# Kernel tuning notes

Hardware: AMD Instinct MI355X
Metric: run time of the kernel (lower is better)

The kernel has to match this reference:

```python
import math
import jax, jax.numpy as jnp
from jax import lax
import numpy as np

D_MODEL = 1024
BATCH = 8
SEQ = 2048
DEPTH = 1

PLE_DIM = 256
Q_BLOCK = 128

NSA_HEADS = 8
NSA_GROUPS = 2
NSA_HPG = NSA_HEADS // NSA_GROUPS
HEAD_DIM = 64
CMP_BLOCK = 32
CMP_STRIDE = 16
CMP_HIDDEN = 256
SEL_BLOCK = 64
SEL_TOPK = 8
WINDOW = 512
SEL_FORCE = 1.0e4

DIFF_HEADS = 4
DIFF_DH = 64
DIFF_VDIM = 2 * DIFF_DH

PEER_HEADS = 8
PEER_NKEYS = 128
PEER_NEXPERTS = PEER_NKEYS * PEER_NKEYS
PEER_DKEY = 256
PEER_TOPK = 16
PEER_CHUNK = 128

NSA_WIDTH = NSA_HEADS * HEAD_DIM
NSA_KV = NSA_GROUPS * HEAD_DIM
DIFF_QK = DIFF_HEADS * DIFF_DH
DIFF_WIDTH = DIFF_HEADS * DIFF_VDIM
IN_SPLITS = (NSA_WIDTH, 6 * NSA_KV, 3 * NSA_HEADS, 2 * DIFF_QK, 2 * DIFF_QK, DIFF_WIDTH, D_MODEL, D_MODEL)
IN_COLS = NSA_WIDTH + 6 * NSA_KV + 3 * NSA_HEADS + 4 * DIFF_QK + DIFF_WIDTH + 2 * D_MODEL

DEEPNORM_ALPHA = (2.0 * DEPTH) ** 0.25
DEEPNORM_BETA = (8.0 * DEPTH) ** -0.25
NEG = -1.0e30


def alibi_slopes(n):
    return jnp.exp2(-8.0 * jnp.arange(1, n + 1, dtype=jnp.float32) / n)


def layer_norm(x, g, b, eps=1e-5):
    xf = x.astype(jnp.float32)
    mu = jnp.mean(xf, axis=-1, keepdims=True)
    var = jnp.mean(jnp.square(xf - mu), axis=-1, keepdims=True)
    return ((xf - mu) * lax.rsqrt(var + eps) * g.astype(jnp.float32) + b.astype(jnp.float32)).astype(x.dtype)


def masked_softmax(s, mask):
    s = jnp.where(mask, s, NEG)
    m = jnp.max(s, axis=-1, keepdims=True)
    e = jnp.where(mask, jnp.exp(s - m), 0.0)
    return e / jnp.maximum(jnp.sum(e, axis=-1, keepdims=True), 1e-30)


def compress_kv(kv, pos_emb, w1, w2):
    S = kv.shape[2]
    nc = (S - CMP_BLOCK) // CMP_STRIDE + 1
    idx = jnp.arange(nc)[:, None] * CMP_STRIDE + jnp.arange(CMP_BLOCK)[None, :]
    blocks = kv[:, :, idx] + pos_emb
    flat = blocks.reshape(blocks.shape[:3] + (CMP_BLOCK * HEAD_DIM,))
    return jax.nn.gelu(flat @ w1, approximate=False) @ w2


def cmp_to_sel_weights(nc, n_sel):
    c0 = jnp.arange(nc)[:, None] * CMP_STRIDE
    s0 = jnp.arange(n_sel)[None, :] * SEL_BLOCK
    ov = jnp.minimum(c0 + CMP_BLOCK, s0 + SEL_BLOCK) - jnp.maximum(c0, s0)
    return jnp.clip(ov, 0, None).astype(jnp.float32) / CMP_BLOCK


def token_mixers(h, w_in, cmp_pos_k, cmp_pos_v, cmp_k_w1, cmp_k_w2, cmp_v_w1, cmp_v_w2,
                 lam_q1, lam_k1, lam_q2, lam_k2, diff_norm_g, w_branch_nsa, w_branch_diff, w_out, layer_idx):
    B, S, _ = h.shape
    dt = h.dtype
    f32 = jnp.float32
    nq = S // Q_BLOCK
    proj = h @ w_in
    cuts = np.cumsum(IN_SPLITS)[:-1].tolist()
    q_n, kv_n, g_n, q_d, k_d, v_d, gate_a, gate_b = jnp.split(proj, cuts, axis=-1)

    q_n = q_n.reshape(B, S, NSA_GROUPS, NSA_HPG, HEAD_DIM).transpose(0, 2, 3, 1, 4) * (HEAD_DIM ** -0.5)
    kv_n = kv_n.reshape(B, S, 6, NSA_GROUPS, HEAD_DIM).transpose(2, 0, 3, 1, 4)
    k_c, v_c, k_s, v_s, k_w, v_w = [kv_n[j] for j in range(6)]
    kc = compress_kv(k_c, cmp_pos_k, cmp_k_w1, cmp_k_w2)
    vc = compress_kv(v_c, cmp_pos_v, cmp_v_w1, cmp_v_w2)
    nc = kc.shape[2]
    c_end = jnp.arange(nc) * CMP_STRIDE + (CMP_BLOCK - 1)
    n_sel = S // SEL_BLOCK
    k_sel = min(SEL_TOPK, n_sel)
    sel_w = cmp_to_sel_weights(nc, n_sel)
    ks_blk = k_s.reshape(B, NSA_GROUPS, n_sel, SEL_BLOCK, HEAD_DIM)
    vs_blk = v_s.reshape(B, NSA_GROUPS, n_sel, SEL_BLOCK, HEAD_DIM)
    kw_pad = jnp.pad(k_w, ((0, 0), (0, 0), (WINDOW, 0), (0, 0)))
    vw_pad = jnp.pad(v_w, ((0, 0), (0, 0), (WINDOW, 0), (0, 0)))
    gates_n = jax.nn.sigmoid(g_n.reshape(B, nq, Q_BLOCK, NSA_GROUPS, NSA_HPG, 3)).transpose(1, 0, 3, 4, 2, 5)
    slopes_n = alibi_slopes(NSA_HEADS).reshape(NSA_GROUPS, NSA_HPG)[None, :, :, None, None]
    q_n_blk = jnp.moveaxis(q_n.reshape(B, NSA_GROUPS, NSA_HPG, nq, Q_BLOCK, HEAD_DIM), 3, 0)
    bi = jnp.arange(B)[:, None, None, None]
    gi = jnp.arange(NSA_GROUPS)[None, :, None, None]

    q_d = q_d.reshape(B, S, 2, DIFF_HEADS, DIFF_DH) * (DIFF_DH ** -0.5)
    k_d = k_d.reshape(B, S, 2, DIFF_HEADS, DIFF_DH)
    q1_blk = jnp.moveaxis(q_d[:, :, 0].transpose(0, 2, 1, 3).reshape(B, DIFF_HEADS, nq, Q_BLOCK, DIFF_DH), 2, 0)
    q2_blk = jnp.moveaxis(q_d[:, :, 1].transpose(0, 2, 1, 3).reshape(B, DIFF_HEADS, nq, Q_BLOCK, DIFF_DH), 2, 0)
    k1 = k_d[:, :, 0].transpose(0, 2, 1, 3)
    k2 = k_d[:, :, 1].transpose(0, 2, 1, 3)
    v_d = v_d.reshape(B, S, DIFF_HEADS, DIFF_VDIM).transpose(0, 2, 1, 3)
    lam_init = 0.8 - 0.6 * math.exp(-0.3 * layer_idx)
    lam = (jnp.exp(jnp.sum(lam_q1.astype(f32) * lam_k1.astype(f32)))
           - jnp.exp(jnp.sum(lam_q2.astype(f32) * lam_k2.astype(f32))) + lam_init)
    slopes_d = alibi_slopes(DIFF_HEADS)[None, :, None, None]
    key_pos = jnp.arange(S)
    norm_g = diff_norm_g.astype(f32)

    def block(args):
        i, qn, gn, qa, qb = args
        t = i * Q_BLOCK + jnp.arange(Q_BLOCK)
        dist_c = (t[:, None] - c_end[None, :]).astype(f32)
        s = jnp.einsum('bghqd,bgcd->bghqc', qn, kc).astype(f32) - slopes_n * dist_c
        p_cmp = masked_softmax(s, dist_c >= 0)
        o_cmp = jnp.einsum('bghqc,bgcd->bghqd', p_cmp.astype(dt), vc)
        imp = jnp.einsum('bghqc,cj->bgqj', p_cmp, sel_w)
        jb = jnp.arange(n_sel)[None, :]
        cur = (t // SEL_BLOCK)[:, None]
        allowed = jb * SEL_BLOCK <= t[:, None]
        forced = (jb == 0) | (jb == cur) | (jb == cur - 1)
        score = jnp.where(forced, SEL_FORCE, jnp.where(allowed, imp, -SEL_FORCE))
        _, sel = lax.top_k(score, k_sel)
        L = k_sel * SEL_BLOCK
        ks = ks_blk[bi, gi, sel].reshape(B, NSA_GROUPS, Q_BLOCK, L, HEAD_DIM)
        vs = vs_blk[bi, gi, sel].reshape(B, NSA_GROUPS, Q_BLOCK, L, HEAD_DIM)
        pos = (sel[..., None] * SEL_BLOCK + jnp.arange(SEL_BLOCK)).reshape(B, NSA_GROUPS, Q_BLOCK, L)
        dist_s = (t[None, None, :, None] - pos).astype(f32)[:, :, None]
        s = jnp.einsum('bghqd,bgqld->bghql', qn, ks).astype(f32) - slopes_n * dist_s
        o_slc = jnp.einsum('bghql,bgqld->bghqd', masked_softmax(s, dist_s >= 0).astype(dt), vs)
        kw = lax.dynamic_slice_in_dim(kw_pad, i * Q_BLOCK, WINDOW + Q_BLOCK, axis=2)
        vw = lax.dynamic_slice_in_dim(vw_pad, i * Q_BLOCK, WINDOW + Q_BLOCK, axis=2)
        wpos = i * Q_BLOCK - WINDOW + jnp.arange(WINDOW + Q_BLOCK)
        dist_w = t[:, None] - wpos[None, :]
        mask_w = (dist_w >= 0) & (dist_w < WINDOW) & (wpos[None, :] >= 0)
        s = jnp.einsum('bghqd,bgld->bghql', qn, kw).astype(f32) - slopes_n * dist_w.astype(f32)
        o_win = jnp.einsum('bghql,bgld->bghqd', masked_softmax(s, mask_w).astype(dt), vw)
        o_nsa = gn[..., 0:1] * o_cmp + gn[..., 1:2] * o_slc + gn[..., 2:3] * o_win
        o_nsa = o_nsa.transpose(0, 3, 1, 2, 4).reshape(B, Q_BLOCK, NSA_WIDTH)
        dist_d = (t[:, None] - key_pos[None, :]).astype(f32)
        mask_d = dist_d >= 0
        bias = -slopes_d * dist_d
        a1 = masked_softmax(jnp.einsum('bhqd,bhkd->bhqk', qa, k1).astype(f32) + bias, mask_d)
        a2 = masked_softmax(jnp.einsum('bhqd,bhkd->bhqk', qb, k2).astype(f32) + bias, mask_d)
        o = jnp.einsum('bhqk,bhkv->bhqv', (a1 - lam * a2).astype(dt), v_d).astype(f32)
        o = o * lax.rsqrt(jnp.mean(o * o, axis=-1, keepdims=True) + 1e-5) * norm_g * (1.0 - lam_init)
        o_diff = o.astype(dt).transpose(0, 2, 1, 3).reshape(B, Q_BLOCK, DIFF_WIDTH)
        return o_nsa, o_diff

    o_nsa, o_diff = lax.map(block, (jnp.arange(nq), q_n_blk, gates_n, q1_blk, q2_blk))
    o_nsa = jnp.moveaxis(o_nsa, 0, 1).reshape(B, S, NSA_WIDTH)
    o_diff = jnp.moveaxis(o_diff, 0, 1).reshape(B, S, DIFF_WIDTH)
    merged = (jax.nn.sigmoid(gate_a) * (o_nsa @ w_branch_nsa)
              + jax.nn.sigmoid(gate_b) * (o_diff @ w_branch_diff))
    return merged @ w_out


def peer_ffn(h, wq, subkeys1, subkeys2, u_tab, v_tab):
    B, S, D = h.shape
    f32 = jnp.float32
    q = (h @ wq).reshape(B, S, PEER_HEADS, 2, PEER_DKEY // 2)
    s1 = jnp.einsum('bshc,kc->bshk', q[:, :, :, 0], subkeys1).astype(f32)
    s2 = jnp.einsum('bshc,kc->bshk', q[:, :, :, 1], subkeys2).astype(f32)
    v1, i1 = lax.top_k(s1, PEER_TOPK)
    v2, i2 = lax.top_k(s2, PEER_TOPK)
    cand = (v1[..., :, None] + v2[..., None, :]).reshape(B, S, PEER_HEADS, PEER_TOPK * PEER_TOPK)
    cid = (i1[..., :, None] * PEER_NKEYS + i2[..., None, :]).reshape(B, S, PEER_HEADS, PEER_TOPK * PEER_TOPK)
    sc, pick = lax.top_k(cand, PEER_TOPK)
    eid = jnp.take_along_axis(cid, pick, axis=-1)
    g = jax.nn.softmax(sc, axis=-1).astype(h.dtype)
    n_chunk = (B * S) // PEER_CHUNK
    xs = h.reshape(n_chunk, PEER_CHUNK, D)
    es = eid.reshape(n_chunk, PEER_CHUNK, PEER_HEADS, PEER_TOPK)
    gs = g.reshape(n_chunk, PEER_CHUNK, PEER_HEADS, PEER_TOPK)

    def chunk(args):
        xc, ec, gc = args
        u = u_tab[ec]
        v = v_tab[ec]
        a = jax.nn.gelu(jnp.einsum('cd,chkd->chk', xc, u), approximate=False)
        return jnp.einsum('chk,chkd->cd', gc * a, v)

    return lax.map(chunk, (xs, es, gs)).reshape(B, S, D)


def setup_inputs(seed: int = 0) -> dict:
    key = jax.random.key(seed)
    ks = jax.random.split(key, 32)
    f32 = jnp.float32
    L = DEPTH

# ... rest of the reference not shown
```

## Files before the change

### kernel.hip

```cpp
#include <hip/hip_runtime.h>
#include <hip/hip_cooperative_groups.h>
#include <cstdio>
#include <cstring>
namespace cg = cooperative_groups;

#ifndef PHASE_MASK
#define PHASE_MASK 0x7ff
#endif
#ifndef REPEAT_MASK
#define REPEAT_MASK 0
#endif
#ifndef PROBE_SEL
#define PROBE_SEL 3
#endif
#ifndef EXTRA_SYNCS
#define EXTRA_SYNCS 0
#endif
#ifndef MULTI_LAUNCH
#define MULTI_LAUNCH 0
#endif

#define DI __device__ __forceinline__
typedef short bf16x8 __attribute__((ext_vector_type(8)));
typedef short s16x4 __attribute__((ext_vector_type(4)));
typedef float f32x16 __attribute__((ext_vector_type(16)));
typedef float f32x4 __attribute__((ext_vector_type(4)));
typedef float f32x2 __attribute__((ext_vector_type(2)));
typedef unsigned u32x4 __attribute__((ext_vector_type(4)));
typedef unsigned u32x2 __attribute__((ext_vector_type(2)));
typedef __bf16 bf2_t __attribute__((ext_vector_type(2)));
typedef unsigned short bf16_t;

#define MFMA(a, b, c) __builtin_amdgcn_mfma_f32_32x32x16_bf16((a), (b), (c), 0, 0, 0)

constexpr int T = 16384, SEQ = 2048, DM = 1024;
constexpr int NTHR = 512;
constexpr int PJ = 2176;
constexpr int NPHASE = 11;
constexpr size_t MiB = 1u << 20;
constexpr size_t WS_WINR = 0, WS_WGATE = 6 * MiB, WS_WBN = 10 * MiB, WS_WBD = 11 * MiB, WS_WOUT = 12 * MiB, WS_WQ = 14 * MiB,
                 WS_WPG = 18 * MiB, WS_WPP = 20 * MiB, WS_CW1K = 21 * MiB, WS_CW1V = 22 * MiB, WS_SMALL = 23 * MiB,
                 WS_XB = 24 * MiB, WS_R = 56 * MiB;
constexpr size_t SM_CW2K = WS_SMALL, SM_CW2V = WS_SMALL + 32768, SM_SK1 = WS_SMALL + 65536, SM_SK2 = WS_SMALL + 98304,
                 SM_CBIAS = WS_SMALL + 131072  , SM_LAM = SM_CBIAS + 32768, SM_BAR = SM_LAM + 1024;
constexpr size_t R_PROJ = WS_R, R_VT = WS_R + 68 * MiB, R_HID = WS_R + 92 * MiB, R_KC = WS_R + 94 * MiB, R_VCT = R_KC + 262144,
                 R_ONSA = WS_R + 95 * MiB, R_ODIFF = WS_R + 111 * MiB;
constexpr size_t R_MERGED = WS_R, R_UB = WS_R + 32 * MiB, R_VB = WS_R + 64 * MiB, R_EID = WS_R + 96 * MiB, R_GW = WS_R + 104 * MiB;
constexpr size_t R_UB8 = WS_R + 32 * MiB, R_VB8 = WS_R + 48 * MiB, R_USC = WS_R + 64 * MiB, R_VSC = R_USC + 65536;
constexpr size_t WS_H1 = 184 * MiB;
constexpr int LDS_GEMM = 147456;
constexpr int LDS_BYTES = LDS_GEMM + 64;
constexpr float LN_ALPHA = 1.189207115f;
constexpr float NEGBIG = -1.0e30f;
constexpr float MINIT = -1.0e9f;

struct TJob { const float* src; bf16_t* dst; int ld, col0, ncols, npad, K, tile0; };
constexpr int MAXJOBS = 24;
struct Params {
  const float* in[28];
  float* out;
  unsigned char* ws;
  TJob jobs[MAXJOBS];
  int njobs, ntiles_t, ph_lo, ph_hi;
};

DI unsigned pack2(float a, float b) { f32x2 v = {a, b}; return __builtin_bit_cast(unsigned, __builtin_convertvector(v, bf2_t)); }
DI bf16_t f2bf(float a) { return (bf16_t)(pack2(a, 0.f) & 0xffffu); }
DI float sigmoidf_(float x) { return 1.f / (1.f + __expf(-x)); }
DI float geluf_(float x) { return 0.5f * x * (1.f + erff(x * 0.70710678118f)); }
DI float bflo(unsigned w) { return __uint_as_float(w << 16); }
DI float bfhi(unsigned w) { return __uint_as_float(w & 0xffff0000u); }
DI int crow_(int i, int h) { return (i & 3) + 8 * (i >> 2) + 4 * h; }
DI u32x4 cvt8(f32x4 a, f32x4 b) { u32x4 r; r[0] = pack2(a[0], a[1]); r[1] = pack2(a[2], a[3]); r[2] = pack2(b[0], b[1]); r[3] = pack2(b[2], b[3]); return r; }
DI f32x16 zero16() { f32x16 z; for (int i = 0; i < 16; ++i) z[i] = 0.f; return z; }

template <int TM, int TN, bool DEEP = true, class AL, class BL>
DI void gemm_kloop(f32x16 (&acc)[TM][TN], const int nk, AL aload, BL bload, unsigned char* smem) {
  constexpr int BM = 128 * TM, BN = 64 * TN;
  constexpr int STAGE = (BM + BN) * 144;
  const int tid = threadIdx.x, lane = tid & 63, w = tid >> 6, wr = w >> 1, wc = w & 1, l32 = lane & 31, h = lane >> 5;
  u32x4 ra0[2 * TM], rb0[TN], ra1[2 * TM], rb1[TN];
#define GLOAD(RA, RB, KT) { _Pragma("unroll") for (int i = 0; i < 2 * TM; ++i) { int c = tid + i * NTHR; RA[i] = aload(c >> 3, (c & 7) * 8, (KT)); } \
                            _Pragma("unroll") for (int i = 0; i < TN; ++i) { int c = tid + i * NTHR; RB[i] = bload(c >> 3, (c & 7) * 8, (KT)); } }
#define LSTORE(RA, RB, ST) { unsigned char* dA_ = smem + (ST) * STAGE; \
                            _Pragma("unroll") for (int i = 0; i < 2 * TM; ++i) { int c = tid + i * NTHR; *(u32x4*)(dA_ + (c >> 3) * 144 + (c & 7) * 16) = RA[i]; } \
                            _Pragma("unroll") for (int i = 0; i < TN; ++i) { int c = tid + i * NTHR; *(u32x4*)(dA_ + BM * 144 + (c >> 3) * 144 + (c & 7) * 16) = RB[i]; } }
#define COMPUTE(ST) { const unsigned char* sA = smem + (ST) * STAGE; const unsigned char* sB = sA + BM * 144; \
    _Pragma("unroll") for (int ks = 0; ks < 4; ++ks) { bf16x8 a[TM], b[TN]; \
      _Pragma("unroll") for (int tm = 0; tm < TM; ++tm) a[tm] = *(const bf16x8*)(sA + (wr * TM * 32 + tm * 32 + l32) * 144 + (ks * 2 + h) * 16); \
      _Pragma("unroll") for (int tn = 0; tn < TN; ++tn) b[tn] = *(const bf16x8*)(sB + (wc * TN * 32 + tn * 32 + l32) * 144 + (ks * 2 + h) * 16); \
      _Pragma("unroll") for (int tm = 0; tm < TM; ++tm) _Pragma("unroll") for (int tn = 0; tn < TN; ++tn) acc[tm][tn] = MFMA(a[tm], b[tn], acc[tm][tn]); } }
  if (!DEEP) {
    GLOAD(ra0, rb0, 0);
    __syncthreads();
    LSTORE(ra0, rb0, 0);
    __syncthreads();
// ... 61 lines not shown
}
template <int TM, int TN, class F>
DI void gemm_epi_cols(f32x16 (&acc)[TM][TN], unsigned char* smem, F f) {
  const int tid = threadIdx.x, lane = tid & 63, w = tid >> 6, wr = w >> 1, wc = w & 1, l32 = lane & 31, h = lane >> 5;
  constexpr int RS = TN * 32 + 4;
  float* st = (float*)smem + w * (32 * RS);
#pragma unroll
  for (int tm = 0; tm < TM; ++tm) {
#pragma unroll
    for (int tn = 0; tn < TN; ++tn)
#pragma unroll
      for (int i = 0; i < 16; ++i) st[crow_(i, h) * RS + tn * 32 + l32] = acc[tm][tn][i];
    __builtin_amdgcn_s_waitcnt(0xc07f);
#pragma unroll
    for (int i = 0; i < TN * 2; ++i) {
      const int idx = i * 64 + lane, col = idx % (TN * 32), rg = idx / (TN * 32);
      float v[8];
#pragma unroll
      for (int r = 0; r < 8; ++r) v[r] = st[(rg * 8 + r) * RS + col];
      f(wr * TM * 32 + tm * 32 + rg * 8, wc * TN * 32 + col, v);
    }
    __builtin_amdgcn_s_waitcnt(0xc07f);
  }
}
template <int TM, int TN>
DI void zero_acc(f32x16 (&acc)[TM][TN]) {
#pragma unroll
  for (int a = 0; a < TM; ++a)
#pragma unroll
    for (int b = 0; b < TN; ++b) acc[a][b] = zero16();
}
DI u32x4 ldg16(const bf16_t* p) { return *(const u32x4*)p; }

DI void phase_prep(const Params& P, unsigned char* smem) {
  const int tid = threadIdx.x;
  float* tl = (float*)smem;
  for (int tile = blockIdx.x; tile < P.ntiles_t; tile += gridDim.x) {
    int j = 0;
    while (j + 1 < P.njobs && P.jobs[j + 1].tile0 <= tile) ++j;
    const float* src = P.jobs[j].src; bf16_t* dst = P.jobs[j].dst;
    const int ld = P.jobs[j].ld, col0 = P.jobs[j].col0, ncols = P.jobs[j].ncols, K = P.jobs[j].K;
    const int lt = tile - P.jobs[j].tile0, nkt = K >> 6, nt = lt / nkt, k0 = (lt - nt * nkt) << 6;
    __syncthreads();
#pragma unroll
    for (int i = 0; i < 8; ++i) {
      int idx = tid + i * NTHR, kk = idx >> 6, nn = idx & 63, n = nt * 64 + nn;
      tl[kk * 65 + nn] = (n < ncols) ? src[(size_t)(k0 + kk) * ld + col0 + n] : 0.f;
    }
    __syncthreads();
#pragma unroll
    for (int i = 0; i < 4; ++i) {
      int idx = tid + i * NTHR, nn = idx >> 5, kp = idx & 31;
      *(unsigned*)(dst + (size_t)(nt * 64 + nn) * K + k0 + kp * 2) = pack2(tl[(kp * 2) * 65 + nn], tl[(kp * 2 + 1) * 65 + nn]);
    }
  }
  {
    const float* x = P.in[0]; bf16_t* xb = (bf16_t*)(P.ws + WS_XB);
    for (size_t i = (size_t)blockIdx.x * NTHR + tid; i < (size_t)T * DM / 8; i += (size_t)gridDim.x * NTHR) {
      f32x4 a = *(const f32x4*)(x + i * 8), b = *(const f32x4*)(x + i * 8 + 4);
      *(u32x4*)(xb + i * 8) = cvt8(a, b);
    }
    for (int i = blockIdx.x * NTHR + tid; i < 2 * 16384 / 8; i += gridDim.x * NTHR) {
      const int which = i >> 11, e = (i & 2047) * 8;
      const float* s = P.in[20 + which] + e;
      *(u32x4*)((bf16_t*)(P.ws + (which ? SM_SK2 : SM_SK1)) + e) = cvt8(*(const f32x4*)s, *(const f32x4*)(s + 4));
    }
  }
  if (blockIdx.x < 16) {
    const int which = tid >> 8, n = tid & 255, kb = blockIdx.x * 128;
    const float* pos = P.in[3 + which]; const float* w1 = P.in[which ? 7 : 5];
    float s = 0.f;
    for (int k = kb; k < kb + 128; ++k) s += pos[k] * w1[(size_t)k * 256 + n];
    ((float*)(P.ws + SM_CBIAS))[blockIdx.x * 512 + tid] = s;
  }
  if (blockIdx.x == 16 && tid == 0) {
    float a = 0.f, b = 0.f;
    for (int i = 0; i < 64; ++i) { a += P.in[9][i] * P.in[10][i]; b += P.in[11][i] * P.in[12][i]; }
    *(float*)(P.ws + SM_LAM) = expf(a) - expf(b) + 0.2f;
  }
}

DI void phase_inproj(const Params& P, unsigned char* smem) {
  const bf16_t* xb = (const bf16_t*)(P.ws + WS_XB);
  const bf16_t* wt = (const bf16_t*)(P.ws + WS_WINR);
  bf16_t* proj = (bf16_t*)(P.ws + R_PROJ);
  bf16_t* vT = (bf16_t*)(P.ws + R_VT);
  const int wc = (threadIdx.x >> 6) & 1;
  for (int tile = blockIdx.x; tile < 64 * 12; tile += gridDim.x) {
    const int mt = tile / 12, nt = tile - mt * 12;
    const int m0 = mt * 256, n0 = nt * 256;
    f32x16 acc[2][4]; zero_acc(acc);
    gemm_kloop<2, 4, false>(acc, 16,
      [&](int r, int ko, int kt) { return ldg16(xb + (size_t)(m0 + r) * DM + kt * 64 + ko); },
      [&](int r, int ko, int kt) { return ldg16(wt + (size_t)min(n0 + r, 2943) * DM + kt * 64 + ko); }, smem);
    const int seg = nt * 2 + wc;
    if (seg < 17) {
      const float sc = (seg < 4 || (seg >= 8 && seg < 12)) ? 0.125f : 1.f;
      const bool sg = (seg == 16);
      gemm_epi_rows<2, 4>(acc, smem, [&](int m, int n, f32x4 v) {
        if (sg) { v[0] = sigmoidf_(v[0]); v[1] = sigmoidf_(v[1]); v[2] = sigmoidf_(v[2]); v[3] = sigmoidf_(v[3]); }
        else v *= sc;
        u32x2 o = {pack2(v[0], v[1]), pack2(v[2], v[3])};
        *(u32x2*)(proj + (size_t)(m0 + m) * PJ + n0 + n) = o;
      });
    } else if (seg < 23) {
      gemm_epi_cols<2, 4>(acc, smem, [&](int m, int n, const float (&v)[8]) {
        const int mm = m0 + m, b = mm >> 11, sq = mm & 2047, c = n0 + n - 2176;
        u32x4 o = {pack2(v[0], v[1]), pack2(v[2], v[3]), pack2(v[4], v[5]), pack2(v[6], v[7])};
        *(u32x4*)(vT + ((size_t)(b * 768 + c) * SEQ + sq)) = o;
      });
    }
  }
}

DI void phase_cmp1(const Params& P, unsigned char* smem) {
  const bf16_t* proj = (const bf16_t*)(P.ws + R_PROJ);
  bf16_t* hid = (bf16_t*)(P.ws + R_HID);
  const float* cb = (const float*)(P.ws + SM_CBIAS);
  for (int tile = blockIdx.x; tile < 32; tile += gridDim.x) {
    const int which = tile >> 4, mt = (tile >> 1) & 7, nt = tile & 1;
    const bf16_t* w1 = (const bf16_t*)(P.ws + (which ? WS_CW1V : WS_CW1K));
    const int colbase = which ? 896 : 512;
    f32x16 acc[2][2]; zero_acc(acc);
    gemm_kloop<2, 2>(acc, 32,
      [&](int r, int ko, int kt) {
        const int m = mt * 256 + r, bg = m >> 7, c = min(m & 127, 126), b = bg >> 1, g = bg & 1;
        return ldg16(proj + (size_t)(b * SEQ + c * 16 + kt) * PJ + colbase + g * 64 + ko); },
      [&](int r, int ko, int kt) { return ldg16(w1 + (size_t)(nt * 128 + r) * 2048 + kt * 64 + ko); }, smem);
    gemm_epi_rows<2, 2>(acc, smem, [&](int m, int n, f32x4 v) {
      const int nn = nt * 128 + n;
      f32x4 bias = {0.f, 0.f, 0.f, 0.f};
#pragma unroll
      for (int j = 0; j < 16; ++j) bias += *(const f32x4*)(cb + j * 512 + which * 256 + nn);
      v += bias;
      u32x2 o = {pack2(geluf_(v[0]), geluf_(v[1])), pack2(geluf_(v[2]), geluf_(v[3]))};
      *(u32x2*)(hid + ((size_t)which * 2048 + mt * 256 + m) * 256 + nn) = o;
    });
  }
}
DI void phase_cmp2(const Params& P, unsigned char* smem) {
  const bf16_t* hid = (const bf16_t*)(P.ws + R_HID);
  bf16_t* kc = (bf16_t*)(P.ws + R_KC);
  bf16_t* vcT = (bf16_t*)(P.ws + R_VCT);
  for (int tile = blockIdx.x; tile < 16; tile += gridDim.x) {
    const int which = tile >> 3, mt = tile & 7;
    const bf16_t* w2 = (const bf16_t*)(P.ws + (which ? SM_CW2V : SM_CW2K));
    f32x16 acc[2][1]; zero_acc(acc);
    gemm_kloop<2, 1>(acc, 4,
      [&](int r, int ko, int kt) { return ldg16(hid + ((size_t)which * 2048 + mt * 256 + r) * 256 + kt * 64 + ko); },
      [&](int r, int ko, int kt) { return ldg16(w2 + (size_t)r * 256 + kt * 64 + ko); }, smem);
    gemm_epi<2, 1>(acc, [&](int m, int n, float v0, float v1, float v2, float v3) {
      const int mm = mt * 256 + m, bg = mm >> 7, c = mm & 127;
// ... 307 lines not shown
  if (map == 1) {
#pragma unroll
    for (int d = 0; d < 4; ++d)
#pragma unroll
      for (int i = 0; i < 16; ++i) ex[(qt * 64 + d * 16 + i) * 64 + lane] = o[d][i] * inv;
  }
  __syncthreads();
  if (map == 0) {
    const float lam = __uint_as_float(__hip_atomic_load((const unsigned*)(P.ws + SM_LAM), __ATOMIC_RELAXED, __HIP_MEMORY_SCOPE_AGENT));
    float ss = 0.f;
#pragma unroll
    for (int d = 0; d < 4; ++d)
#pragma unroll
      for (int i = 0; i < 16; ++i) {
        const float v = o[d][i] * inv - lam * ex[(qt * 64 + d * 16 + i) * 64 + lane];
        o[d][i] = v; ss += v * v;
      }
    ss += __shfl_xor(ss, 32);
    const float r = rsqrtf(ss * (1.f / 128.f) + 1.0e-5f) * 0.8f;
    const float* ng = P.in[13];
    bf16_t* od = (bf16_t*)(P.ws + R_ODIFF) + token * 512 + head * 128;
#pragma unroll
    for (int d = 0; d < 4; ++d)
#pragma unroll
      for (int gq = 0; gq < 4; ++gq) {
        const int dv = d * 32 + 8 * gq + 4 * h;
        const f32x4 gg = *(const f32x4*)(ng + dv);
        u32x2 v = {pack2(o[d][4 * gq] * r * gg[0], o[d][4 * gq + 1] * r * gg[1]), pack2(o[d][4 * gq + 2] * r * gg[2], o[d][4 * gq + 3] * r * gg[3])};
        *(u32x2*)(od + dv) = v;
      }
  }
}

#ifndef ATTN_SEL
#define ATTN_SEL 3
#endif
DI void phase_attn(const Params& P, unsigned char* smem, const int asel) {
  if (ATTN_SEL & asel & 1) {
#pragma unroll 1
    for (int it = blockIdx.x; it < 512; it += gridDim.x) {
      const int bh = it & 31, qb = (it < 256) ? 15 - (it >> 5) : (it >> 5) - 8;
      diff_item(P, bh * 16 + qb, smem);
    }
  }
  asm volatile("" ::: "memory");
  if (ATTN_SEL & asel & 2) {
#pragma unroll 1
    for (int i2 = blockIdx.x; i2 < 512; i2 += gridDim.x) {
      const int bg = i2 & 15, qb = (i2 < 256) ? 31 - (i2 >> 4) : (i2 >> 4) - 16;
      nsa_item(P, bg * 32 + qb, smem);
    }
  }
}

DI void phase_merge(const Params& P, unsigned char* smem) {
  const bf16_t* xb = (const bf16_t*)(P.ws + WS_XB);
  const bf16_t* wg = (const bf16_t*)(P.ws + WS_WGATE);
  const bf16_t* wbn = (const bf16_t*)(P.ws + WS_WBN);
  const bf16_t* wbd = (const bf16_t*)(P.ws + WS_WBD);
  const bf16_t* onsa = (const bf16_t*)(P.ws + R_ONSA);
  const bf16_t* odiff = (const bf16_t*)(P.ws + R_ODIFF);
  bf16_t* merged = (bf16_t*)(P.ws + R_MERGED);
  for (int tile = blockIdx.x; tile < 64 * 16; tile += gridDim.x) {
    const int mt = tile >> 4, nt = tile & 15, m0 = mt * 256, n0 = nt * 64;
    f32x16 res[2][1]; zero_acc(res);
#pragma unroll 1
    for (int br = 0; br < 2; ++br) {
      f32x16 ga[2][1], va[2][1]; zero_acc(ga); zero_acc(va);
      const bf16_t* wgb = wg + (size_t)br * 1024 * DM;
      gemm_kloop<2, 1>(ga, 16,
        [&](int r, int ko, int kt) { return ldg16(xb + (size_t)(m0 + r) * DM + kt * 64 + ko); },
        [&](int r, int ko, int kt) { return ldg16(wgb + (size_t)(n0 + r) * DM + kt * 64 + ko); }, smem);
      const bf16_t* oa = br ? odiff : onsa; const bf16_t* wb = br ? wbd : wbn;
      gemm_kloop<2, 1>(va, 8,
        [&](int r, int ko, int kt) { return ldg16(oa + (size_t)(m0 + r) * 512 + kt * 64 + ko); },
        [&](int r, int ko, int kt) { return ldg16(wb + (size_t)(n0 + r) * 512 + kt * 64 + ko); }, smem);
#pragma unroll
      for (int tm = 0; tm < 2; ++tm)
#pragma unroll
// ... 3 lines not shown
      u32x2 o = {pack2(v[0], v[1]), pack2(v[2], v[3])};
      *(u32x2*)(merged + (size_t)(m0 + m) * DM + n0 + n) = o;
    });
  }
}
DI void phase_outproj(const Params& P, unsigned char* smem) {
  const bf16_t* merged = (const bf16_t*)(P.ws + R_MERGED);
  const bf16_t* wo = (const bf16_t*)(P.ws + WS_WOUT);
  const float* x = P.in[0];
  for (int tile = blockIdx.x; tile < 64 * 8; tile += gridDim.x) {
    const int mt = tile >> 3, nt = tile & 7, m0 = mt * 256, n0 = nt * 128;
    f32x16 acc[2][2]; zero_acc(acc);
    gemm_kloop<2, 2>(acc, 16,
      [&](int r, int ko, int kt) { return ldg16(merged + (size_t)(m0 + r) * DM + kt * 64 + ko); },
      [&](int r, int ko, int kt) { return ldg16(wo + (size_t)(n0 + r) * DM + kt * 64 + ko); }, smem);
    gemm_epi_rows<2, 2>(acc, smem, [&](int m, int n, f32x4 v) {
      const size_t o = (size_t)(m0 + m) * DM + n0 + n;
      const f32x4 xv = *(const f32x4*)(x + o);
      *(f32x4*)(P.out + o) = xv * LN_ALPHA + v;
    });
  }
}
DI float wave_sum(float v) {
#pragma unroll
  for (int off = 32; off >= 1; off >>= 1) v += __shfl_xor(v, off);
  return v;
}
DI void phase_ln1(const Params& P) {
  const int tid = threadIdx.x, lane = tid & 63, w = tid >> 6;
  const float* gam = P.in[17]; const float* bet = P.in[18];
  bf16_t* hb = (bf16_t*)(P.ws + WS_XB);
  for (int row = blockIdx.x * 8 + w; row < T; row += gridDim.x * 8) {
    const float* r = P.out + (size_t)row * DM;
    float* wr_ = (float*)(P.ws + WS_H1) + (size_t)row * DM;
    f32x4 v[4];
    v[0] = *(const f32x4*)(r + lane * 8); v[1] = *(const f32x4*)(r + lane * 8 + 4); v[2] = *(const f32x4*)(r + 512 + lane * 8); v[3] = *(const f32x4*)(r + 512 + lane * 8 + 4);
    float s = 0.f;
#pragma unroll
    for (int i = 0; i < 4; ++i) s += v[i][0] + v[i][1] + v[i][2] + v[i][3];
    const float mu = wave_sum(s) * (1.f / 1024.f);
    float ss = 0.f;
#pragma unroll
    for (int i = 0; i < 4; ++i)
#pragma unroll
      for (int k = 0; k < 4; ++k) { const float d = v[i][k] - mu; ss += d * d; }
    const float rs = rsqrtf(wave_sum(ss) * (1.f / 1024.f) + 1.0e-5f);
#pragma unroll
    for (int i = 0; i < 4; ++i) {
      const int c = (i >> 1) * 512 + lane * 8 + (i & 1) * 4;
      const f32x4 gg = *(const f32x4*)(gam + c), bb = *(const f32x4*)(bet + c);
#pragma unroll
      for (int k = 0; k < 4; ++k) v[i][k] = (v[i][k] - mu) * rs * gg[k] + bb[k];
      *(f32x4*)(wr_ + c) = v[i];
    }
    *(u32x4*)(hb + (size_t)row * DM + lane * 8) = cvt8(v[0], v[1]);
    *(u32x4*)(hb + (size_t)row * DM + 512 + lane * 8) = cvt8(v[2], v[3]);
  }
  for (int row = blockIdx.x * 8 + w; row < 32768; row += gridDim.x * 8) {
    const int which = row >> 14, rr = row & 16383;
    const float* sp = P.in[22 + which] + (size_t)rr * DM + lane * 16;
    f32x4 a[4];
#pragma unroll
    for (int i = 0; i < 4; ++i) a[i] = *(const f32x4*)(sp + i * 4);
    float mx = 0.f;
#pragma unroll
    for (int i = 0; i < 4; ++i)
#pragma unroll
      for (int k = 0; k < 4; ++k) mx = fmaxf(mx, fabsf(a[i][k]));
#pragma unroll
    for (int off = 32; off >= 1; off >>= 1) mx = fmaxf(mx, __shfl_xor(mx, off));
    const float sc = mx > 0.f ? 256.f / mx : 1.f;
    u32x4 o;
#pragma unroll
    for (int i = 0; i < 4; ++i) {
      int wd = 0;
      wd = __builtin_amdgcn_cvt_pk_fp8_f32(a[i][0] * sc, a[i][1] * sc, wd, false);
      wd = __builtin_amdgcn_cvt_pk_fp8_f32(a[i][2] * sc, a[i][3] * sc, wd, true);
      o[i] = (unsigned)wd;
    }
    *(u32x4*)(P.ws + (which ? R_VB8 : R_UB8) + (size_t)rr * 1024 + lane * 16) = o;
    if (lane == 0) ((float*)(P.ws + R_USC))[row] = mx > 0.f ? mx * (1.f / 256.f) : 1.f;
  }
}

DI void bubble16(float (&tv)[16], float v) {
#pragma unroll
  for (int k = 0; k < 16; ++k) { const float hi = fmaxf(tv[k], v); v = fminf(tv[k], v); tv[k] = hi; }
}
DI void phase_route(const Params& P, unsigned char* smem) {
  const int tid = threadIdx.x, lane = tid & 63, w = tid >> 6, l32 = lane & 31, h = lane >> 5;
  const bf16_t* hb = (const bf16_t*)(P.ws + WS_XB);
// ... 143 lines not shown
  const unsigned char* ub = P.ws + R_UB8;
  const unsigned char* vb = P.ws + R_VB8;
  const float* usc = (const float*)(P.ws + R_USC);
  const float* vsc = (const float*)(P.ws + R_VSC);
  const float* gam = P.in[24]; const float* bet = P.in[25];
  bf16_t* hb = (bf16_t*)(P.ws + WS_XB);
  const int sub = (lane >> 3) & 7;
  const bool b5 = (lane & 32) != 0, b4 = (lane & 16) != 0, b3 = (lane & 8) != 0;
  unsigned char* wbase = smem + w * 5120;
  u32x2* srt = (u32x2*)wbase;
  int* cnt = (int*)(wbase + 4096);
  int* off = (int*)(wbase + 4096 + 256);
  int* cur = (int*)(wbase + 4096 + 512);
  __syncthreads();
  for (int grp = blockIdx.x * 8 + w; grp < T / 4; grp += gridDim.x * 8) {
    const int tok0 = grp * 4;
    f32x2 x[4][8], acc[4][8];
#pragma unroll
    for (int tk = 0; tk < 4; ++tk) {
      const u32x2* rec = (const u32x2*)(P.ws + R_EID) + (size_t)(tok0 + tk) * 128;
      const u32x2 r0 = rec[lane], r1 = rec[64 + lane];
      if (lane < 16) cnt[tk * 16 + lane] = 0;
      const int c0 = (int)(r0[0] >> 11), c1 = (int)(r1[0] >> 11);
      atomicAdd(&cnt[tk * 16 + c0], 1); atomicAdd(&cnt[tk * 16 + c1], 1);
      if (lane < 16) {
        int sacc = 0;
        for (int j = 0; j < 16; ++j) sacc += (j < lane) ? cnt[tk * 16 + j] : 0;
        off[tk * 16 + lane] = sacc; cur[tk * 16 + lane] = sacc;
      }
      const int p0 = atomicAdd(&cur[tk * 16 + c0], 1);
      srt[tk * 128 + p0] = r0;
      const int p1 = atomicAdd(&cur[tk * 16 + c1], 1);
      srt[tk * 128 + p1] = r1;
      const float* rin = (const float*)(P.ws + WS_H1) + (size_t)(tok0 + tk) * DM + lane * 16;
#pragma unroll
      for (int i = 0; i < 4; ++i) { const f32x4 a = *(const f32x4*)(rin + i * 4); x[tk][2 * i] = f32x2{a[0], a[1]}; x[tk][2 * i + 1] = f32x2{a[2], a[3]}; }
#pragma unroll
      for (int k = 0; k < 8; ++k) acc[tk][k] = f32x2{0.f, 0.f};
    }
    __builtin_amdgcn_s_waitcnt(0xc07f);
#pragma unroll 1
    for (int c = 0; c < 8; ++c) {
#pragma unroll
      for (int tk = 0; tk < 4; ++tk) {
        const int n = __builtin_amdgcn_readfirstlane(cnt[tk * 16 + c]);
        const int base = __builtin_amdgcn_readfirstlane(off[tk * 16 + c]);
        gather_batch<0>(ub, vb, usc, vsc, srt + tk * 128, base, n, x[tk], acc[tk], lane, sub, b5, b4, b3);
      }
    }
#pragma unroll
    for (int tk = 0; tk < 4; ++tk) {
      float* r = P.out + (size_t)(tok0 + tk) * DM + lane * 16;
      float y[16];
      float s = 0.f;
#pragma unroll
      for (int k = 0; k < 8; ++k) { y[2 * k] = acc[tk][k][0] + LN_ALPHA * x[tk][k][0]; y[2 * k + 1] = acc[tk][k][1] + LN_ALPHA * x[tk][k][1]; s += y[2 * k] + y[2 * k + 1]; }
      const float mu = wave_sum(s) * (1.f / 1024.f);
      float ss = 0.f;
#pragma unroll
      for (int k = 0; k < 16; ++k) { const float dd = y[k] - mu; ss += dd * dd; }
      const float rs = rsqrtf(wave_sum(ss) * (1.f / 1024.f) + 1.0e-5f);
      f32x4 o[4];
#pragma unroll
      for (int i = 0; i < 4; ++i) {
        const int cc = lane * 16 + i * 4;
        const f32x4 gg = *(const f32x4*)(gam + cc), bb = *(const f32x4*)(bet + cc);
#pragma unroll
        for (int k = 0; k < 4; ++k) o[i][k] = (y[i * 4 + k] - mu) * rs * gg[k] + bb[k];
        *(f32x4*)(r + i * 4) = o[i];
      }
      *(u32x4*)(hb + (size_t)(tok0 + tk) * DM + lane * 16) = cvt8(o[0], o[1]);
      *(u32x4*)(hb + (size_t)(tok0 + tk) * DM + lane * 16 + 8) = cvt8(o[2], o[3]);
    }
  }
}

DI void phase_final(const Params& P, unsigned char* smem, const bool dry) {
  const bf16_t* hb = (const bf16_t*)(P.ws + WS_XB);
  const bf16_t* wpg = (const bf16_t*)(P.ws + WS_WPG);
  const bf16_t* wpp = (const bf16_t*)(P.ws + WS_WPP);
  const float* pp = P.in[1];
  for (int tile = blockIdx.x; tile < 64 * 8; tile += gridDim.x) {
    const int mt = tile >> 3, nt = tile & 7, m0 = mt * 256, n0 = nt * 128;
    f32x16 ag[2][2], ap[2][2]; zero_acc(ag); zero_acc(ap);
    gemm_kloop<2, 2>(ag, 16,
      [&](int r, int ko, int kt) { return ldg16(hb + (size_t)(m0 + r) * DM + kt * 64 + ko); },
      [&](int r, int ko, int kt) { return ldg16(wpg + (size_t)(n0 + r) * DM + kt * 64 + ko); }, smem);
    gemm_kloop<2, 2>(ap, 4,
      [&](int r, int ko, int kt) { const float* s = pp + (size_t)(m0 + r) * 256 + kt * 64 + ko; return cvt8(*(const f32x4*)s, *(const f32x4*)(s + 4)); },
      [&](int r, int ko, int kt) { return ldg16(wpp + (size_t)(n0 + r) * 256 + kt * 64 + ko); }, smem);
#pragma unroll
    for (int tm = 0; tm < 2; ++tm)
#pragma unroll
      for (int tn = 0; tn < 2; ++tn)
#pragma unroll
        for (int i = 0; i < 16; ++i) ag[tm][tn][i] = sigmoidf_(ag[tm][tn][i]) * ap[tm][tn][i];
    gemm_epi_rows<2, 2>(ag, smem, [&](int m, int n, f32x4 v) {
      const size_t o = (size_t)(m0 + m) * DM + n0 + n;
      const f32x4 hv = *(const f32x4*)(P.out + o);
      float* dst = dry ? (float*)(P.ws + WS_H1) : P.out;
      *(f32x4*)(dst + o) = hv + v;
    });
  }
}

#define XB_TMO      128
#define XB_XCNT(j)  (256  + 64 * (j))
#define XB_XSUB(j)  (1280 + 64 * (j))
#define XB_XGEN(j)  (2304 + 64 * (j))
#define XB_TOP      3328
#define XB_TOPGEN   3392
#define XCD_BAR_WORDS 3456
#define XB_SPIN_CAP (1u << 18)
#define LAS __attribute__((address_space(3)))

__device__ __forceinline__ unsigned xb_ld(unsigned* p)              { return __hip_atomic_load(p, __ATOMIC_RELAXED, __HIP_MEMORY_SCOPE_AGENT); }
__device__ __forceinline__ unsigned xb_add(unsigned* p, unsigned v) { return __hip_atomic_fetch_add(p, v, __ATOMIC_RELAXED, __HIP_MEMORY_SCOPE_AGENT); }
__device__ __forceinline__ unsigned xb_xcc_id() { return (unsigned)__builtin_amdgcn_s_getreg((3 << 11) | 20) & 0xFu; }
#define XB_SPIN(cond, bar) do { unsigned _sp = 0; while (cond) { __builtin_amdgcn_s_sleep(1); \
    if ((++_sp & 255u) == 0u) { if (xb_ld(&(bar)[XB_TMO])) break; if (_sp > XB_SPIN_CAP) { atomicAdd(&(bar)[XB_TMO], 1u); break; } } } } while (0)

struct XcdBarrier {
    unsigned* bar; unsigned x;
    volatile LAS unsigned* st;
};

__device__ __forceinline__ XcdBarrier xcd_barrier_post(unsigned* bar, volatile LAS unsigned* st) {
    XcdBarrier b; b.bar = bar; b.x = xb_xcc_id(); b.st = st;
    if (threadIdx.x == 0) (void)xb_add(&bar[XB_XCNT(b.x)], 1u);
    return b;
}
__device__ __forceinline__ void xcd_barrier_complete(unsigned* bar, unsigned x, unsigned& nloc, unsigned& nx) {
    const unsigned G = gridDim.x * gridDim.y * gridDim.z;
// ... 52 lines not shown
      if (++sp > (1u << 24)) break;
    }
    __builtin_amdgcn_fence(__ATOMIC_ACQUIRE, "agent");
    asm volatile("s_waitcnt vmcnt(0)" ::: "memory");
  }
  __syncthreads();
}

__global__ void __launch_bounds__(NTHR) mk_fwd(Params P) {
  extern __shared__ __attribute__((aligned(16))) unsigned char smem[];
  cg::grid_group grid = cg::this_grid();
  unsigned* bar_ctr = (unsigned*)(P.ws + SM_BAR);
  if (P.ph_lo > 1000) grid.sync();
  XcdBarrier xb;
  {
    volatile LAS unsigned* stw = (volatile LAS unsigned*)(smem + LDS_GEMM);
    if (threadIdx.x == 0) { stw[0] = 0u; stw[1] = 0u; stw[2] = 0u; stw[3] = 0u; }
    __syncthreads();
    if (P.ph_hi - P.ph_lo > 1) xb = xcd_barrier_post(bar_ctr, stw);
    else { xb.bar = bar_ctr; xb.x = 0; xb.st = stw; }
  }
  if ((PHASE_MASK & (1 << 0)) && P.ph_lo <= 0 && 0 < P.ph_hi) {
    if (P.ph_lo < 0) xcd_barrier(xb);
    for (int rep = 0; rep < (((REPEAT_MASK >> 0) & 1) ? 2 : 1); ++rep) phase_prep(P, smem);
    asm volatile("" ::: "memory");
  }
  if ((PHASE_MASK & (1 << 1)) && P.ph_lo <= 1 && 1 < P.ph_hi) {
    if (P.ph_lo < 1) xcd_barrier(xb);
    for (int rep = 0; rep < (((REPEAT_MASK >> 1) & 1) ? 2 : 1); ++rep) phase_inproj(P, smem);
    asm volatile("" ::: "memory");
  }
  if ((PHASE_MASK & (1 << 2)) && P.ph_lo <= 2 && 2 < P.ph_hi) {
    if (P.ph_lo < 2) xcd_barrier(xb);
    for (int rep = 0; rep < (((REPEAT_MASK >> 2) & 1) ? 2 : 1); ++rep) phase_cmp1(P, smem);
    asm volatile("" ::: "memory");
  }
  if ((PHASE_MASK & (1 << 3)) && P.ph_lo <= 3 && 3 < P.ph_hi) {
    if (P.ph_lo < 3) xcd_barrier(xb);
    for (int rep = 0; rep < (((REPEAT_MASK >> 3) & 1) ? 2 : 1); ++rep) phase_cmp2(P, smem);
    asm volatile("" ::: "memory");
  }
  if ((PHASE_MASK & (1 << 4)) && P.ph_lo <= 4 && 4 < P.ph_hi) {
    if (P.ph_lo < 4) xcd_barrier(xb);
    for (int rep = 0; rep < (((REPEAT_MASK >> 4) & 1) ? 2 : 1); ++rep) phase_attn(P, smem, rep == 0 ? 3 : PROBE_SEL);
    asm volatile("" ::: "memory");
  }
  if ((PHASE_MASK & (1 << 5)) && P.ph_lo <= 5 && 5 < P.ph_hi) {
    if (P.ph_lo < 5) xcd_barrier(xb);
    for (int rep = 0; rep < (((REPEAT_MASK >> 5) & 1) ? 2 : 1); ++rep) phase_merge(P, smem);
    asm volatile("" ::: "memory");
  }
  if ((PHASE_MASK & (1 << 6)) && P.ph_lo <= 6 && 6 < P.ph_hi) {
    if (P.ph_lo < 6) xcd_barrier(xb);
    for (int rep = 0; rep < (((REPEAT_MASK >> 6) & 1) ? 2 : 1); ++rep) phase_outproj(P, smem);
    asm volatile("" ::: "memory");
  }
  if ((PHASE_MASK & (1 << 7)) && P.ph_lo <= 7 && 7 < P.ph_hi) {
    if (P.ph_lo < 7) xcd_barrier(xb);
    for (int rep = 0; rep < (((REPEAT_MASK >> 7) & 1) ? 2 : 1); ++rep) phase_ln1(P);
    asm volatile("" ::: "memory");
  }
  if ((PHASE_MASK & (1 << 8)) && P.ph_lo <= 8 && 8 < P.ph_hi) {
    if (P.ph_lo < 8) xcd_barrier(xb);
    for (int rep = 0; rep < (((REPEAT_MASK >> 8) & 1) ? 2 : 1); ++rep) phase_route(P, smem);
    asm volatile("" ::: "memory");
  }
  if ((PHASE_MASK & (1 << 9)) && P.ph_lo <= 9 && 9 < P.ph_hi) {
    if (P.ph_lo < 9) xcd_barrier(xb);
    for (int rep = 0; rep < (((REPEAT_MASK >> 9) & 1) ? 2 : 1); ++rep) phase_gather(P, smem);
    asm volatile("" ::: "memory");
  }
  if ((PHASE_MASK & (1 << 10)) && P.ph_lo <= 10 && 10 < P.ph_hi) {
    if (P.ph_lo < 10) xcd_barrier(xb);
    for (int rep = 0; rep < (((REPEAT_MASK >> 10) & 1) ? 2 : 1); ++rep) phase_final(P, smem, (((REPEAT_MASK >> 10) & 1) != 0) && rep == 0);
    for (int xs = 0; xs < EXTRA_SYNCS; ++xs) xcd_barrier(xb);
    asm volatile("" ::: "memory");
  }
// ... 4 lines not shown
  j.src = src; j.dst = (bf16_t*)(p.ws + dst_off); j.ld = ld; j.col0 = col0; j.ncols = ncols; j.npad = npad; j.K = K; j.tile0 = p.ntiles_t;
  p.ntiles_t += (npad / 64) * (K / 64);
}

extern "C" void kernel_launch(void* const* d_in, const int* in_sizes, int n_in, void* d_out, int out_size, void* d_ws, size_t ws_size, hipStream_t stream) {
  static int grid = 0;
  if (grid == 0) {
    int dev = 0, cus = 0, per_cu = 0;
    hipGetDevice(&dev);
    hipDeviceGetAttribute(&cus, hipDeviceAttributeMultiprocessorCount, dev);
    hipFuncSetAttribute((const void*)mk_fwd, hipFuncAttributeMaxDynamicSharedMemorySize, LDS_BYTES);
    hipOccupancyMaxActiveBlocksPerMultiprocessor(&per_cu, (const void*)mk_fwd, NTHR, LDS_BYTES);
    if (per_cu < 1) { fprintf(stderr, "occupancy query returned %d\n", per_cu); per_cu = 1; }
    grid = cus * per_cu;
    (void)hipGetLastError();
  }
  Params p;
  memset(&p, 0, sizeof(p));
  for (int i = 0; i < 28; ++i) p.in[i] = (const float*)d_in[i];
  p.out = (float*)d_out; p.ws = (unsigned char*)d_ws;
  const float* w_in = p.in[2];
  const size_t e2 = 2;
  add_job(p, w_in, WS_WINR + e2 * 0 * 1024, 4888, 0, 512, 512, 1024);
  add_job(p, w_in, WS_WINR + e2 * 512 * 1024, 4888, 512, 128, 128, 1024);
  add_job(p, w_in, WS_WINR + e2 * 640 * 1024, 4888, 768, 128, 128, 1024);
  add_job(p, w_in, WS_WINR + e2 * 768 * 1024, 4888, 1024, 128, 128, 1024);
  add_job(p, w_in, WS_WINR + e2 * 896 * 1024, 4888, 640, 128, 128, 1024);
  add_job(p, w_in, WS_WINR + e2 * 1024 * 1024, 4888, 1304, 512, 512, 1024);
  add_job(p, w_in, WS_WINR + e2 * 1536 * 1024, 4888, 1816, 512, 512, 1024);
  add_job(p, w_in, WS_WINR + e2 * 2048 * 1024, 4888, 1280, 24, 128, 1024);
  add_job(p, w_in, WS_WINR + e2 * 2176 * 1024, 4888, 896, 128, 128, 1024);
  add_job(p, w_in, WS_WINR + e2 * 2304 * 1024, 4888, 1152, 128, 128, 1024);
  add_job(p, w_in, WS_WINR + e2 * 2432 * 1024, 4888, 2328, 512, 512, 1024);
  add_job(p, w_in, WS_WGATE, 4888, 2840, 2048, 2048, 1024);
  add_job(p, p.in[14], WS_WBN, 1024, 0, 1024, 1024, 512);
  add_job(p, p.in[15], WS_WBD, 1024, 0, 1024, 1024, 512);
  add_job(p, p.in[16], WS_WOUT, 1024, 0, 1024, 1024, 1024);
  add_job(p, p.in[19], WS_WQ, 2048, 0, 2048, 2048, 1024);
  add_job(p, p.in[27], WS_WPG, 1024, 0, 1024, 1024, 1024);
  add_job(p, p.in[26], WS_WPP, 1024, 0, 1024, 1024, 256);
  add_job(p, p.in[5], WS_CW1K, 256, 0, 256, 256, 2048);
  add_job(p, p.in[7], WS_CW1V, 256, 0, 256, 256, 2048);
  add_job(p, p.in[6], SM_CW2K, 64, 0, 64, 64, 256);
  add_job(p, p.in[8], SM_CW2V, 64, 0, 64, 64, 256);
#if MULTI_LAUNCH
  for (int ph = 0; ph < NPHASE; ++ph) {
    p.ph_lo = ph; p.ph_hi = ph + 1;
    hipLaunchKernelGGL(mk_fwd, dim3(grid), dim3(NTHR), LDS_BYTES, stream, p);
  }
#else
  p.ph_lo = 0; p.ph_hi = NPHASE;
  (void)hipMemsetAsync((char*)d_ws + SM_BAR, 0, XCD_BAR_WORDS * 4, stream);
  void* args[] = {&p};
  hipError_t e = hipLaunchCooperativeKernel((const void*)mk_fwd, dim3(grid), dim3(NTHR), args, LDS_BYTES, stream);
  if (e != hipSuccess) fprintf(stderr, "cooperative launch failed: %s (grid %d)\n", hipGetErrorString(e), grid);
#endif
}
```

Baseline: 1.451 ms.

## Overlap diff attention, late weight transposes and fp8 conversion via dynamic work queue

Replaces the separate cmp1 phase and the diff-attention part of the attention phase with a single atomic-counter work queue. That queue interleaves cmp1 tiles, differential-attention items, PEER fp8 conversion items and the transposes of weights not needed until later. Only the weights needed early are transposed in the prep phase, which shortens the critical path before the first GEMM and fills idle time in the attention phase with independent work. Workspace regions are relocated so the fp8 buffers do not collide, and the LN1 output is written in place to the output buffer instead of a separate H1 buffer. This risks contention on the queue counter and interference between the memory-bound and compute-bound items that now run together.

```diff
diff --git a/kernel.hip b/kernel.hip
--- a/kernel.hip
+++ b/kernel.hip
@@ -46,7 +46,7 @@
 constexpr size_t R_PROJ = WS_R, R_VT = WS_R + 68 * MiB, R_HID = WS_R + 92 * MiB, R_KC = WS_R + 94 * MiB, R_VCT = R_KC + 262144,
                  R_ONSA = WS_R + 95 * MiB, R_ODIFF = WS_R + 111 * MiB;
 constexpr size_t R_MERGED = WS_R, R_UB = WS_R + 32 * MiB, R_VB = WS_R + 64 * MiB, R_EID = WS_R + 96 * MiB, R_GW = WS_R + 104 * MiB;
-constexpr size_t R_UB8 = WS_R + 32 * MiB, R_VB8 = WS_R + 48 * MiB, R_USC = WS_R + 64 * MiB, R_VSC = R_USC + 65536;
+constexpr size_t R_UB8 = 184 * MiB, R_VB8 = 200 * MiB, R_USC = 216 * MiB, R_VSC = R_USC + 65536;
 constexpr size_t WS_H1 = 184 * MiB;
 constexpr int LDS_GEMM = 147456;
 constexpr int LDS_BYTES = LDS_GEMM + 64;
@@ -61,7 +61,7 @@
   float* out;
   unsigned char* ws;
   TJob jobs[MAXJOBS];
-  int njobs, ntiles_t, ph_lo, ph_hi;
+  int njobs, ntiles_t, ntiles_early, pad0, ph_lo, ph_hi;
 };
 
 DI unsigned pack2(float a, float b) { f32x2 v = {a, b}; return __builtin_bit_cast(unsigned, __builtin_convertvector(v, bf2_t)); }
@@ -189,28 +189,30 @@
 }
 DI u32x4 ldg16(const bf16_t* p) { return *(const u32x4*)p; }
 
+DI void transpose_tile(const Params& P, int tile, unsigned char* smem) {
+  const int tid = threadIdx.x;
+  float* tl = (float*)smem;
+  int j = 0;
+  while (j + 1 < P.njobs && P.jobs[j + 1].tile0 <= tile) ++j;
+  const float* src = P.jobs[j].src; bf16_t* dst = P.jobs[j].dst;
+  const int ld = P.jobs[j].ld, col0 = P.jobs[j].col0, ncols = P.jobs[j].ncols, K = P.jobs[j].K;
+  const int lt = tile - P.jobs[j].tile0, nkt = K >> 6, nt = lt / nkt, k0 = (lt - nt * nkt) << 6;
+  __syncthreads();
+#pragma unroll
+  for (int i = 0; i < 8; ++i) {
+    int idx = tid + i * NTHR, kk = idx >> 6, nn = idx & 63, n = nt * 64 + nn;
+    tl[kk * 65 + nn] = (n < ncols) ? src[(size_t)(k0 + kk) * ld + col0 + n] : 0.f;
+  }
+  __syncthreads();
+#pragma unroll
+  for (int i = 0; i < 4; ++i) {
+    int idx = tid + i * NTHR, nn = idx >> 5, kp = idx & 31;
+    *(unsigned*)(dst + (size_t)(nt * 64 + nn) * K + k0 + kp * 2) = pack2(tl[(kp * 2) * 65 + nn], tl[(kp * 2 + 1) * 65 + nn]);
+  }
+}
 DI void phase_prep(const Params& P, unsigned char* smem) {
   const int tid = threadIdx.x;
-  float* tl = (float*)smem;
-  for (int tile = blockIdx.x; tile < P.ntiles_t; tile += gridDim.x) {
-    int j = 0;
-    while (j + 1 < P.njobs && P.jobs[j + 1].tile0 <= tile) ++j;
-    const float* src = P.jobs[j].src; bf16_t* dst = P.jobs[j].dst;
-    const int ld = P.jobs[j].ld, col0 = P.jobs[j].col0, ncols = P.jobs[j].ncols, K = P.jobs[j].K;
-    const int lt = tile - P.jobs[j].tile0, nkt = K >> 6, nt = lt / nkt, k0 = (lt - nt * nkt) << 6;
-    __syncthreads();
-#pragma unroll
-    for (int i = 0; i < 8; ++i) {
-      int idx = tid + i * NTHR, kk = idx >> 6, nn = idx & 63, n = nt * 64 + nn;
-      tl[kk * 65 + nn] = (n < ncols) ? src[(size_t)(k0 + kk) * ld + col0 + n] : 0.f;
-    }
-    __syncthreads();
-#pragma unroll
-    for (int i = 0; i < 4; ++i) {
-      int idx = tid + i * NTHR, nn = idx >> 5, kp = idx & 31;
-      *(unsigned*)(dst + (size_t)(nt * 64 + nn) * K + k0 + kp * 2) = pack2(tl[(kp * 2) * 65 + nn], tl[(kp * 2 + 1) * 65 + nn]);
-    }
-  }
+  for (int tile = blockIdx.x; tile < P.ntiles_early; tile += gridDim.x) transpose_tile(P, tile, smem);
   {
     const float* x = P.in[0]; bf16_t* xb = (bf16_t*)(P.ws + WS_XB);
     for (size_t i = (size_t)blockIdx.x * NTHR + tid; i < (size_t)T * DM / 8; i += (size_t)gridDim.x * NTHR) {
@@ -270,11 +272,11 @@
   }
 }
 
-DI void phase_cmp1(const Params& P, unsigned char* smem) {
+DI void cmp1_tile(const Params& P, int tile, unsigned char* smem) {
   const bf16_t* proj = (const bf16_t*)(P.ws + R_PROJ);
   bf16_t* hid = (bf16_t*)(P.ws + R_HID);
   const float* cb = (const float*)(P.ws + SM_CBIAS);
-  for (int tile = blockIdx.x; tile < 32; tile += gridDim.x) {
+  {
     const int which = tile >> 4, mt = (tile >> 1) & 7, nt = tile & 1;
     const bf16_t* w1 = (const bf16_t*)(P.ws + (which ? WS_CW1V : WS_CW1K));
     const int colbase = which ? 896 : 512;
@@ -648,19 +650,42 @@
   }
 }
 
+DI void fp8_conv_item(const Params& P, int item);
 #ifndef ATTN_SEL
 #define ATTN_SEL 3
 #endif
-DI void phase_attn(const Params& P, unsigned char* smem, const int asel) {
-  if (ATTN_SEL & asel & 1) {
-#pragma unroll 1
-    for (int it = blockIdx.x; it < 512; it += gridDim.x) {
-      const int bh = it & 31, qb = (it < 256) ? 15 - (it >> 5) : (it >> 5) - 8;
-      diff_item(P, bh * 16 + qb, smem);
-    }
-  }
-  asm volatile("" ::: "memory");
-  if (ATTN_SEL & asel & 2) {
+DI void phase_queue(const Params& P, unsigned char* smem, unsigned* qctr, const bool dyn) {
+  const int ng = (P.ntiles_t - P.ntiles_early + 7) >> 3;
+  const int nm = 512 + ng;
+  const int total = 32 + 512 + nm;
+  volatile int* sidx = (volatile int*)(smem + LDS_GEMM + 32);
+  int idx = blockIdx.x;
+  while (true) {
+    if (dyn) {
+      __syncthreads();
+      if (threadIdx.x == 0) *sidx = (int)__hip_atomic_fetch_add(qctr, 1u, __ATOMIC_RELAXED, __HIP_MEMORY_SCOPE_AGENT);
+      __syncthreads();
+      idx = *sidx;
+    }
+    if (idx >= total) break;
+    if (idx < 32) cmp1_tile(P, idx, smem);
+    else {
+      const int j = idx - 32;
+      int kind, it;
+      if (j < 1024) { kind = j & 1; it = j >> 1; } else { kind = 1; it = j - 512; }
+      if (kind == 0) {
+        if (ATTN_SEL & 1) { const int bh = it & 31, qb = 15 - (it >> 5); diff_item(P, bh * 16 + qb, smem); }
+      } else if (it < 512) fp8_conv_item(P, it);
+      else {
+        const int t0 = P.ntiles_early + (it - 512) * 8;
+        for (int tt = t0; tt < min(t0 + 8, P.ntiles_t); ++tt) transpose_tile(P, tt, smem);
+      }
+    }
+    if (!dyn) idx += gridDim.x;
+  }
+}
+DI void phase_nsa(const Params& P, unsigned char* smem) {
+  if (ATTN_SEL & 2) {
 #pragma unroll 1
     for (int i2 = blockIdx.x; i2 < 512; i2 += gridDim.x) {
       const int bg = i2 & 15, qb = (i2 < 256) ? 31 - (i2 >> 4) : (i2 >> 4) - 16;
@@ -730,7 +755,7 @@
   bf16_t* hb = (bf16_t*)(P.ws + WS_XB);
   for (int row = blockIdx.x * 8 + w; row < T; row += gridDim.x * 8) {
     const float* r = P.out + (size_t)row * DM;
-    float* wr_ = (float*)(P.ws + WS_H1) + (size_t)row * DM;
+    float* wr_ = P.out + (size_t)row * DM;
     f32x4 v[4];
     v[0] = *(const f32x4*)(r + lane * 8); v[1] = *(const f32x4*)(r + lane * 8 + 4); v[2] = *(const f32x4*)(r + 512 + lane * 8); v[3] = *(const f32x4*)(r + 512 + lane * 8 + 4);
     float s = 0.f;
@@ -754,7 +779,12 @@
     *(u32x4*)(hb + (size_t)row * DM + lane * 8) = cvt8(v[0], v[1]);
     *(u32x4*)(hb + (size_t)row * DM + 512 + lane * 8) = cvt8(v[2], v[3]);
   }
-  for (int row = blockIdx.x * 8 + w; row < 32768; row += gridDim.x * 8) {
+}
+
+DI void fp8_conv_item(const Params& P, int item) {
+  const int tid = threadIdx.x, lane = tid & 63, w = tid >> 6;
+  for (int rr_ = 0; rr_ < 8; ++rr_) {
+    const int row = item * 64 + w * 8 + rr_;
     const int which = row >> 14, rr = row & 16383;
     const float* sp = P.in[22 + which] + (size_t)rr * DM + lane * 16;
     f32x4 a[4];
@@ -964,7 +994,7 @@
       srt[tk * 128 + p0] = r0;
       const int p1 = atomicAdd(&cur[tk * 16 + c1], 1);
       srt[tk * 128 + p1] = r1;
-      const float* rin = (const float*)(P.ws + WS_H1) + (size_t)(tok0 + tk) * DM + lane * 16;
+      const float* rin = P.out + (size_t)(tok0 + tk) * DM + lane * 16;
 #pragma unroll
       for (int i = 0; i < 4; ++i) { const f32x4 a = *(const f32x4*)(rin + i * 4); x[tk][2 * i] = f32x2{a[0], a[1]}; x[tk][2 * i + 1] = f32x2{a[2], a[3]}; }
 #pragma unroll
@@ -1030,7 +1060,7 @@
     gemm_epi_rows<2, 2>(ag, smem, [&](int m, int n, f32x4 v) {
       const size_t o = (size_t)(m0 + m) * DM + n0 + n;
       const f32x4 hv = *(const f32x4*)(P.out + o);
-      float* dst = dry ? (float*)(P.ws + WS_H1) : P.out;
+      float* dst = dry ? (float*)(P.ws + WS_R + 32 * MiB) : P.out;
       *(f32x4*)(dst + o) = hv + v;
     });
   }
@@ -1149,7 +1179,7 @@
   }
   if ((PHASE_MASK & (1 << 2)) && P.ph_lo <= 2 && 2 < P.ph_hi) {
     if (P.ph_lo < 2) xcd_barrier(xb);
-    for (int rep = 0; rep < (((REPEAT_MASK >> 2) & 1) ? 2 : 1); ++rep) phase_cmp1(P, smem);
+    phase_queue(P, smem, bar_ctr + 8, (P.ph_hi - P.ph_lo) > 1);
     asm volatile("" ::: "memory");
   }
   if ((PHASE_MASK & (1 << 3)) && P.ph_lo <= 3 && 3 < P.ph_hi) {
@@ -1159,7 +1189,7 @@
   }
   if ((PHASE_MASK & (1 << 4)) && P.ph_lo <= 4 && 4 < P.ph_hi) {
     if (P.ph_lo < 4) xcd_barrier(xb);
-    for (int rep = 0; rep < (((REPEAT_MASK >> 4) & 1) ? 2 : 1); ++rep) phase_attn(P, smem, rep == 0 ? 3 : PROBE_SEL);
+    for (int rep = 0; rep < (((REPEAT_MASK >> 4) & 1) ? 2 : 1); ++rep) phase_nsa(P, smem);
     asm volatile("" ::: "memory");
   }
   if ((PHASE_MASK & (1 << 5)) && P.ph_lo <= 5 && 5 < P.ph_hi) {
@@ -1230,6 +1260,11 @@
   add_job(p, w_in, WS_WINR + e2 * 2176 * 1024, 4888, 896, 128, 128, 1024);
   add_job(p, w_in, WS_WINR + e2 * 2304 * 1024, 4888, 1152, 128, 128, 1024);
   add_job(p, w_in, WS_WINR + e2 * 2432 * 1024, 4888, 2328, 512, 512, 1024);
+  add_job(p, p.in[5], WS_CW1K, 256, 0, 256, 256, 2048);
+  add_job(p, p.in[7], WS_CW1V, 256, 0, 256, 256, 2048);
+  add_job(p, p.in[6], SM_CW2K, 64, 0, 64, 64, 256);
+  add_job(p, p.in[8], SM_CW2V, 64, 0, 64, 64, 256);
+  p.ntiles_early = p.ntiles_t;
   add_job(p, w_in, WS_WGATE, 4888, 2840, 2048, 2048, 1024);
   add_job(p, p.in[14], WS_WBN, 1024, 0, 1024, 1024, 512);
   add_job(p, p.in[15], WS_WBD, 1024, 0, 1024, 1024, 512);
@@ -1237,10 +1272,6 @@
   add_job(p, p.in[19], WS_WQ, 2048, 0, 2048, 2048, 1024);
   add_job(p, p.in[27], WS_WPG, 1024, 0, 1024, 1024, 1024);
   add_job(p, p.in[26], WS_WPP, 1024, 0, 1024, 1024, 256);
-  add_job(p, p.in[5], WS_CW1K, 256, 0, 256, 256, 2048);
-  add_job(p, p.in[7], WS_CW1V, 256, 0, 256, 256, 2048);
-  add_job(p, p.in[6], SM_CW2K, 64, 0, 64, 64, 256);
-  add_job(p, p.in[8], SM_CW2V, 64, 0, 64, 64, 256);
 #if MULTI_LAUNCH
   for (int ph = 0; ph < NPHASE; ++ph) {
     p.ph_lo = ph; p.ph_hi = ph + 1;
```

Result: no change. 1.433 ms (-1.3%).
